# Kernel optimization log

Hardware: AMD Instinct MI355X
Metric: run time of the kernel (lower is better)

## Reference

```python
"""Hybrid decoder layer with parallel head groups (Hymba-style integration).

One pre-RMSNorm, one combined input projection whose output columns are partitioned
between two token mixers that read the same normalised input:
  A: causal sliding-window grouped-query attention (window 128) with learned per-head
     attention sinks (gpt-oss style), banded 128-query blocks.
  B: causal dilated sliding-window attention (LongNet mixture of dilations): every B head
     evaluates the (window, dilation) patterns (128,1), (512,4), (2048,16). Keys at
     distances 0, d, 2d, ..., window are gathered by stride (sequence regrouped into
     stride-d subsequences) and the three pattern outputs are combined with weights
     proportional to their softmax denominators.
Both mixers use QK-norm and partial rotary (first quarter of head dims, theta 5e5).
Head-group outputs are concatenated and mapped by one output projection, followed by a
pre-RMSNorm squared-ReLU MLP.

Inputs:  x (BATCH, SEQ, D_MODEL) float32, positions (BATCH, SEQ) int32, per-layer
         parameters stacked on a leading DEPTH axis.
Output:  (BATCH, SEQ, D_MODEL).
"""
import jax, jax.numpy as jnp
from jax import lax

D_MODEL = 1024
BATCH = 32
SEQ = 2048
DEPTH = 1

HEAD_DIM = 64
N_HEADS_A = 8
N_KV_HEADS_A = 2
GROUP_A = N_HEADS_A // N_KV_HEADS_A
N_HEADS_B = 8
WINDOW_A = 128
DILATED_PATTERNS = ((128, 1), (512, 4), (2048, 16))
ROPE_THETA = 500000.0
ROPE_DIM = HEAD_DIM // 4
D_FF = 4 * D_MODEL
BLOCK = 128
EPS = 1e-6

WIDTH_QA = N_HEADS_A * HEAD_DIM
WIDTH_KA = N_KV_HEADS_A * HEAD_DIM
WIDTH_B = N_HEADS_B * HEAD_DIM
MIX_WIDTH = WIDTH_QA + WIDTH_B
PROJ_WIDTH = WIDTH_QA + 2 * WIDTH_KA + 3 * WIDTH_B
SPLITS = (WIDTH_QA,
          WIDTH_QA + WIDTH_KA,
          WIDTH_QA + 2 * WIDTH_KA,
          WIDTH_QA + 2 * WIDTH_KA + WIDTH_B,
          WIDTH_QA + 2 * WIDTH_KA + 2 * WIDTH_B)


def rms_norm(t, gain):
    t32 = t.astype(jnp.float32)
    y = t32 * lax.rsqrt(jnp.mean(t32 * t32, axis=-1, keepdims=True) + EPS)
    return (y * gain.astype(jnp.float32)).astype(t.dtype)


def rope_tables(positions):
    inv_freq = ROPE_THETA ** (-(jnp.arange(0, ROPE_DIM, 2, dtype=jnp.float32) / ROPE_DIM))
    ang = positions.astype(jnp.float32)[..., None] * inv_freq
    return jnp.cos(ang)[:, :, None, :], jnp.sin(ang)[:, :, None, :]


def apply_partial_rope(t, cos, sin):
    rot = t[..., :ROPE_DIM].astype(jnp.float32)
    x1, x2 = rot[..., :ROPE_DIM // 2], rot[..., ROPE_DIM // 2:]
    r = jnp.concatenate([x1 * cos - x2 * sin, x2 * cos + x1 * sin], axis=-1)
    return jnp.concatenate([r.astype(t.dtype), t[..., ROPE_DIM:]], axis=-1)


def banded_attention(q, k, v, max_dist, sinks=None):
    """Causal banded attention: query t sees keys s with 0 <= t - s <= max_dist (<= BLOCK).
    q (N, L, Hkv, G, D); k, v (N, L, Hkv, D); sinks (Hkv, G) or None.
    Returns out (N, L, Hkv, G, D) and log-sum-exp of scores (N, L, Hkv, G) (sink excluded)."""
    n, L, hkv, g, dh = q.shape
    nb = -(-L // BLOCK)
    pad = nb * BLOCK - L
    q = jnp.pad(q, ((0, 0), (0, pad), (0, 0), (0, 0), (0, 0)))
    kv_pad = ((0, 0), (BLOCK, pad), (0, 0), (0, 0))
    kb = jnp.pad(k, kv_pad).reshape(n, nb + 1, BLOCK, hkv, dh)
    vb = jnp.pad(v, kv_pad).reshape(n, nb + 1, BLOCK, hkv, dh)
    kw = jnp.concatenate([kb[:, :-1], kb[:, 1:]], axis=2)
    vw = jnp.concatenate([vb[:, :-1], vb[:, 1:]], axis=2)
    qb = q.reshape(n, nb, BLOCK, hkv, g, dh)
    s = jnp.einsum('nbqhgd,nbkhd->nbhgqk', qb, kw,
                   preferred_element_type=jnp.float32) * (dh ** -0.5)
    qi = jnp.arange(BLOCK)[:, None]
    kj = jnp.arange(2 * BLOCK)[None, :]
    dist = BLOCK + qi - kj
    band = (dist >= 0) & (dist <= max_dist)
    blk = jnp.arange(nb)[:, None, None]
    mask = band[None] & ((blk > 0) | (kj[None] >= BLOCK))
    s = jnp.where(mask[:, None, None], s, -jnp.inf)
    m = jnp.max(s, axis=-1)
    if sinks is not None:
        sink = sinks.astype(jnp.float32)[:, :, None]
        m = jnp.maximum(m, sink)
    p = jnp.exp(s - m[..., None])
    den = jnp.sum(p, axis=-1)
    lse = m + jnp.log(den)
    if sinks is not None:
        den = den + jnp.exp(sink - m)
    p = p / den[..., None]
    o = jnp.einsum('nbhgqk,nbkhd->nbqhgd', p.astype(v.dtype), vw)
    o = o.reshape(n, nb * BLOCK, hkv, g, dh)[:, :L]
    lse = jnp.transpose(lse, (0, 1, 4, 2, 3)).reshape(n, nb * BLOCK, hkv, g)[:, :L]
    return o, lse


def dilated_attention(q, k, v):
    """Causal LongNet-style mixture of dilated sliding windows. q, k, v (B, S, H, D)."""
    b, s, h, dh = q.shape
    outs, lses = [], []
    for window, dil in DILATED_PATTERNS:
        sub = s // dil
        def to_sub(t):
            return t.reshape(b, sub, dil, h, dh).transpose(0, 2, 1, 3, 4).reshape(b * dil, sub, h, dh)
        o, lse = banded_attention(to_sub(q)[:, :, :, None], to_sub(k), to_sub(v), window // dil)
        outs.append(o[:, :, :, 0].reshape(b, dil, sub, h, dh).transpose(0, 2, 1, 3, 4).reshape(b, s, h, dh))
        lses.append(lse[..., 0].reshape(b, dil, sub, h).transpose(0, 2, 1, 3).reshape(b, s, h))
    wts = jax.nn.softmax(jnp.stack(lses, axis=0), axis=0)
    out = sum(wts[i][..., None] * outs[i].astype(jnp.float32) for i in range(len(outs)))
    return out.astype(q.dtype)


def setup_inputs(seed: int = 0) -> dict:
    key = jax.random.key(seed)
    ks = jax.random.split(key, 14)
    f32 = jnp.float32
    x = jax.random.normal(ks[0], (BATCH, SEQ, D_MODEL), f32)
    offsets = jax.random.randint(ks[1], (BATCH, 1), 0, 4096, dtype=jnp.int32)
    positions = offsets + jnp.arange(SEQ, dtype=jnp.int32)[None, :]
    gain = lambda k, n: 1.0 + 0.1 * jax.random.normal(k, (DEPTH, n), f32)
    return {
        "x": x,
        "positions": positions,
        "attn_norm_gain": gain(ks[2], D_MODEL),
        "w_in": jax.random.normal(ks[3], (DEPTH, D_MODEL, PROJ_WIDTH), f32) * D_MODEL ** -0.5,
        "q_norm_a": gain(ks[4], HEAD_DIM),
        "k_norm_a": gain(ks[5], HEAD_DIM),
        "sinks_a": 0.5 * jax.random.normal(ks[6], (DEPTH, N_HEADS_A), f32),
        "q_norm_b": gain(ks[7], HEAD_DIM),
        "k_norm_b": gain(ks[8], HEAD_DIM),
        "w_out": jax.random.normal(ks[9], (DEPTH, MIX_WIDTH, D_MODEL), f32) * MIX_WIDTH ** -0.5,
        "mlp_norm_gain": gain(ks[10], D_MODEL),
        "w_up": jax.random.normal(ks[11], (DEPTH, D_MODEL, D_FF), f32) * D_MODEL ** -0.5,
        "w_down": jax.random.normal(ks[12], (DEPTH, D_FF, D_MODEL), f32) * D_FF ** -0.5,
    }


def reference(x, positions, attn_norm_gain, w_in, q_norm_a, k_norm_a, sinks_a,
              q_norm_b, k_norm_b, w_out, mlp_norm_gain, w_up, w_down):
    b, s, _ = x.shape
    cos, sin = rope_tables(positions)
    h = x
    for layer in range(DEPTH):
        hn = rms_norm(h, attn_norm_gain[layer])
        proj = hn @ w_in[layer]
        qa, ka, va, qb, kb, vb = jnp.split(proj, SPLITS, axis=-1)
        qa = qa.reshape(b, s, N_HEADS_A, HEAD_DIM)
        ka = ka.reshape(b, s, N_KV_HEADS_A, HEAD_DIM)
        va = va.reshape(b, s, N_KV_HEADS_A, HEAD_DIM)
        qb = qb.reshape(b, s, N_HEADS_B, HEAD_DIM)
        kb = kb.reshape(b, s, N_HEADS_B, HEAD_DIM)
        vb = vb.reshape(b, s, N_HEADS_B, HEAD_DIM)
        qa = apply_partial_rope(rms_norm(qa, q_norm_a[layer]), cos, sin)
        ka = apply_partial_rope(rms_norm(ka, k_norm_a[layer]), cos, sin)
        qb = apply_partial_rope(rms_norm(qb, q_norm_b[layer]), cos, sin)
        kb = apply_partial_rope(rms_norm(kb, k_norm_b[layer]), cos, sin)
        oa, _ = banded_attention(qa.reshape(b, s, N_KV_HEADS_A, GROUP_A, HEAD_DIM), ka, va,
                                 WINDOW_A - 1, sinks_a[layer].reshape(N_KV_HEADS_A, GROUP_A))
        ob = dilated_attention(qb, kb, vb)
        mix = jnp.concatenate([oa.reshape(b, s, WIDTH_QA), ob.reshape(b, s, WIDTH_B)], axis=-1)
        h = h + mix @ w_out[layer]
        hn = rms_norm(h, mlp_norm_gain[layer])
        h = h + jnp.square(jax.nn.relu(hn @ w_up[layer])) @ w_down[layer]
    return h
```

## Files before the change

kernel.hip:

```cpp
#include <hip/hip_runtime.h>
#include <cstdio>
#include <cstdint>

#ifndef MK_N_LAUNCHES
#define MK_N_LAUNCHES 1
#endif
#ifndef REPEAT_MASK
#define REPEAT_MASK 0
#endif
#define REP(k) for (int rep_ = 0; rep_ < 1 + ((REPEAT_MASK >> (k)) & 1); ++rep_)

namespace pg8 {
#define PG8_LAS __attribute__((address_space(3)))
typedef unsigned short bf16_t;
typedef short bf16x8 __attribute__((ext_vector_type(8)));
typedef float f32x4 __attribute__((ext_vector_type(4)));
typedef unsigned u32x4 __attribute__((ext_vector_type(4)));
constexpr int BM = 256, BK = 64, HALF = 128, HTB = HALF * BK * 2  , STAGE_BYTES = 8 * HTB, NXCD = 8, WGM = 8;

__host__ __device__ __forceinline__ int lds_byte(int r, int c) { const int st = (r >> 4) * 2 + (c >> 5), rr = r & 15, cc = c & 31, ob = rr * 64 + cc * 2; return st * 1024 + (ob ^ (((ob >> 9) & 1) << 5)); }
__host__ __device__ __forceinline__ void stage_rc(int b, int& R, int& C) { const int st = b / 1024, sb = b % 1024, swz = sb ^ (((sb >> 9) & 1) << 5); R = (st >> 1) * 16 + swz / 64; C = (st & 1) * 32 + (swz % 64) / 2; }
__host__ __device__ __forceinline__ int perm32(int rho) { const int n = rho >> 4, i = rho & 15; return 8 * (i >> 2) + 4 * n + (i & 3); }

struct Unit { int pm, pn; };
struct Gemm { const bf16_t* A; const bf16_t* Bt; int M, N, K; };

struct StaticOrder {
    int nM, nN, nwg, G, c;
    __host__ __device__ void init(int M, int N, int G_, int c_) { nM = M / BM; nN = N / BM; nwg = nM * nN; G = G_; c = c_; }
    __host__ __device__ bool next(int i, Unit& u) const {
        const long L = (long)i * G + c; if (L >= nwg) return false;
        int wgid = (int)L; { const int q = nwg / NXCD, r = nwg % NXCD, xcd = wgid % NXCD, off = wgid / NXCD; wgid = (xcd < r ? xcd * (q + 1) : r * (q + 1) + (xcd - r) * q) + off; }
        const int nig = WGM * nN, gid = wgid / nig, fm = gid * WGM, gsz = (nM - fm) < WGM ? (nM - fm) : WGM;
        u.pm = fm + ((wgid % nig) % gsz); u.pn = (wgid % nig) / gsz; return true;
    }
};

__device__ __forceinline__ unsigned cvt_pk_bf16(float lo, float hi) { unsigned r; asm volatile("v_cvt_pk_bf16_f32 %0, %1, %2" : "=v"(r) : "v"(lo), "v"(hi)); return r; }

constexpr float QK_EPS = 1e-6f;
constexpr float C2 = 0.125f * 1.4426950408889634f;

struct EpiQKV {
    bf16_t* O; int ldc; const float* gqa; const float* gka; const float* gqb; const float* gkb; const float* rope;
    __device__ __forceinline__ void operator()(const f32x4 (&acc)[2][2][4][2], const Unit& u, int wr, int wc, int fr, int fq) const {
        const int pn = u.pn; int mode = 0; const float* g = gqa;
        if (pn < 2) { mode = 1; g = gqa; } else if (pn == 2) { if (wc < 2) { mode = 2; g = gka; } } else if (pn < 5) { mode = 1; g = gqb; } else if (pn < 7) { mode = 2; g = gkb; }
        const int row0 = u.pm * BM + wr * 64 + fr, col0 = pn * BM + wc * 64 + 8 * fq;
        if (mode == 0) {
#pragma unroll
            for (int ai = 0; ai < 2; ++ai)
#pragma unroll
                for (int m = 0; m < 4; ++m) { bf16_t* rowp = O + (size_t)(row0 + ai * HALF + m * 16) * ldc + col0;
#pragma unroll
                    for (int bj = 0; bj < 2; ++bj) { const f32x4 v0 = acc[ai][bj][m][0], v1 = acc[ai][bj][m][1]; u32x4 w;
                        w.x = cvt_pk_bf16(v0[0], v0[1]); w.y = cvt_pk_bf16(v0[2], v0[3]); w.z = cvt_pk_bf16(v1[0], v1[1]); w.w = cvt_pk_bf16(v1[2], v1[3]);
                        *(u32x4*)(rowp + bj * 32) = w; } }
            return;
        }
        f32x4 gv[2][2];
#pragma unroll
        for (int bj = 0; bj < 2; ++bj)
#pragma unroll
            for (int n = 0; n < 2; ++n) gv[bj][n] = *(const f32x4*)(g + 32 * bj + 8 * fq + 4 * n);
        const float sc = (mode == 1) ? C2 : 1.0f;
        const float sgn = (fq == 0) ? -1.0f : 1.0f;
#pragma unroll
        for (int ai = 0; ai < 2; ++ai)
#pragma unroll
            for (int m = 0; m < 4; ++m) {
                const int row = row0 + ai * HALF + m * 16;
                float ss = 0.f;
#pragma unroll
                for (int bj = 0; bj < 2; ++bj)
#pragma unroll
                    for (int n = 0; n < 2; ++n) { const f32x4 x = acc[ai][bj][m][n]; ss += (x[0] * x[0] + x[1] * x[1]) + (x[2] * x[2] + x[3] * x[3]); }
                ss += __shfl_xor(ss, 16); ss += __shfl_xor(ss, 32);
                const float rs = __builtin_amdgcn_rsqf(ss * (1.0f / 64.0f) + QK_EPS);
                f32x4 y[2][2];
#pragma unroll
                for (int bj = 0; bj < 2; ++bj)
#pragma unroll
                    for (int n = 0; n < 2; ++n) y[bj][n] = acc[ai][bj][m][n] * rs * gv[bj][n];
                const f32x4 c0 = *(const f32x4*)(rope + (size_t)row * 16), c1 = *(const f32x4*)(rope + (size_t)row * 16 + 4);
                const f32x4 s0 = *(const f32x4*)(rope + (size_t)row * 16 + 8), s1 = *(const f32x4*)(rope + (size_t)row * 16 + 12);
                f32x4 p0, p1;
#pragma unroll
                for (int e = 0; e < 4; ++e) { p0[e] = __shfl_xor(y[0][0][e], 16); p1[e] = __shfl_xor(y[0][1][e], 16); }
                if (fq < 2) { y[0][0] = y[0][0] * c0 + p0 * s0 * sgn; y[0][1] = y[0][1] * c1 + p1 * s1 * sgn; }
                bf16_t* rowp = O + (size_t)row * ldc + col0;
#pragma unroll
// ... 397 lines not shown
#pragma unroll
        for (int c = 0; c < 4; ++c) wm[c] = seg1 ? wg[c] : 0.0f;
        if (cls == 1) {
#pragma unroll
            for (int r = 0; r < 16; ++r) p[r] = (1.0f + wm[r & 3]) * __builtin_amdgcn_exp2f(S[r]);
        } else if (cls == 2) {
#pragma unroll
            for (int r = 0; r < 16; ++r) p[r] = wm[r & 3] * __builtin_amdgcn_exp2f(S[r]);
        } else {
#pragma unroll
            for (int r = 0; r < 16; ++r) { const int dp = Dt - ((r & 3) + 8 * (r >> 2));
                const float w = (((unsigned)dp <= (unsigned)maxd) ? 1.0f : 0.0f) + ((dp >= 0) ? wm[r & 3] : 0.0f);
                p[r] = w * __builtin_amdgcn_exp2f(S[r]); }
        }
        float ls = 0.f;
#pragma unroll
        for (int r = 0; r < 16; ++r) ls += p[r];
        lsum += ls;
        a_bf16x8 pb0, pb1;
        { v4u w0, w1; w0.x = a_cvtpk(p[0], p[1]); w0.y = a_cvtpk(p[2], p[3]); w0.z = a_cvtpk(p[4], p[5]); w0.w = a_cvtpk(p[6], p[7]);
          w1.x = a_cvtpk(p[8], p[9]); w1.y = a_cvtpk(p[10], p[11]); w1.z = a_cvtpk(p[12], p[13]); w1.w = a_cvtpk(p[14], p[15]);
          pb0 = __builtin_bit_cast(a_bf16x8, w0); pb1 = __builtin_bit_cast(a_bf16x8, w1); }
        {
            a_s16x4 lo, hi;
#define ATT_VF (a_bf16x8){lo[0], lo[1], lo[2], lo[3], hi[0], hi[1], hi[2], hi[3]}
            lo = a_vtr(tra);               hi = a_vtr(tra + 512);               o0 = __builtin_amdgcn_mfma_f32_32x32x16_bf16(ATT_VF, pb0, o0, 0, 0, 0);
            lo = a_vtr(tra + 1024);        hi = a_vtr(tra + 1024 + 512);        o0 = __builtin_amdgcn_mfma_f32_32x32x16_bf16(ATT_VF, pb1, o0, 0, 0, 0);
            lo = a_vtr(tra + 2048);        hi = a_vtr(tra + 2048 + 512);        o1 = __builtin_amdgcn_mfma_f32_32x32x16_bf16(ATT_VF, pb0, o1, 0, 0, 0);
            lo = a_vtr(tra + 2048 + 1024); hi = a_vtr(tra + 2048 + 1024 + 512); o1 = __builtin_amdgcn_mfma_f32_32x32x16_bf16(ATT_VF, pb1, o1, 0, 0, 0);
#undef ATT_VF
        }
    }
#undef ATT_LOAD
    const float ltot = lsum + __shfl_xor(lsum, 32) + T.sinkterm;
    const float rl = 1.0f / ltot;
    LAS unsigned char* stg = wl + ATT_STG;
#pragma unroll
    for (int g = 0; g < 4; ++g) {
        typedef unsigned u32x2_t __attribute__((ext_vector_type(2)));
        u32x2_t a, b2;
        a.x = a_cvtpk(o0[4 * g] * rl, o0[4 * g + 1] * rl); a.y = a_cvtpk(o0[4 * g + 2] * rl, o0[4 * g + 3] * rl);
        b2.x = a_cvtpk(o1[4 * g] * rl, o1[4 * g + 1] * rl); b2.y = a_cvtpk(o1[4 * g + 2] * rl, o1[4 * g + 3] * rl);
        *(LAS u32x2_t*)(stg + i * ATT_STG_PITCH + (8 * g + 4 * hh) * 2) = a;
        *(LAS u32x2_t*)(stg + i * ATT_STG_PITCH + (32 + 8 * g + 4 * hh) * 2) = b2;
    }
#pragma unroll
    for (int jj = 0; jj < 4; ++jj) { const int row = jj * 8 + (lane >> 3), ch = lane & 7;
        const v4u v = *(LAS const v4u*)(stg + row * ATT_STG_PITCH + ch * 16);
        *(v4u*)(MIX + (size_t)(T.orow0 + row * T.ors) * D + T.ocol + ch * 8) = v; }
}

__device__ __forceinline__ void attn_phase(const bf16* PROJ, bf16* MIX, const float* gqa, const float* gka, const float* gqb, const float* gkb, const float* sinks, LAS unsigned char* lds, int vcu, int G, int wave, int lane) {
    const float mqa = wave_max(__builtin_fabsf(gqa[lane])), mka = wave_max(__builtin_fabsf(gka[lane])), mqb = wave_max(__builtin_fabsf(gqb[lane])), mkb = wave_max(__builtin_fabsf(gkb[lane]));
    const float shiftA = pg8::C2 * 64.f * mqa * mka, shiftB = pg8::C2 * 64.f * mqb * mkb;
    LAS unsigned char* wl = lds + wave * ATT_WLDS;
    for (int v = vcu; v < BATCH * 8; v += G) {
        const int b = v >> 3, h = v & 7, rowb = b * SEQ;
        for (int k = 0; k < 16; ++k) {
            AttnTask T;
            if (k < 8) {
                const int r = wave & 3, half = wave >> 2, pr = 2 * (k >> 1) + half, c = (k & 1) ? 15 - pr : pr;
                T.qrow0 = rowb + 128 * c + r; T.qrs = 4; T.qcol = COL_QB + h * 64; T.kcol = COL_KB + h * 64; T.vcol = COL_VB + h * 64;
                T.n1 = c + 1; T.row1 = rowb + r; T.D01 = 32 * c;
                T.kt2lo = (c == 0) ? 4 : 0; T.kt2hi = 8; T.row2 = rowb + 128 * c - 128; T.D02 = 128 + r; T.qstep2 = 4; T.maxd2 = 128;
                T.orow0 = T.qrow0; T.ors = 4; T.ocol = 512 + h * 64; T.shift = shiftB; T.sinkterm = 0.f;
            } else {
                const int c = wave + 8 * (k - 8);
                T.qrow0 = rowb + 32 * c; T.qrs = 1; T.qcol = COL_QA + h * 64; T.kcol = COL_KA + (h >> 2) * 64; T.vcol = COL_VA + (h >> 2) * 64;
                T.n1 = 0; T.row1 = rowb; T.D01 = 0;
                T.kt2lo = (c < 4) ? 4 - c : 0; T.kt2hi = 5; T.row2 = rowb + 32 * c - 128; T.D02 = 128; T.qstep2 = 1; T.maxd2 = 127;
                T.orow0 = T.qrow0; T.ors = 1; T.ocol = h * 64; T.shift = shiftA; T.sinkterm = __builtin_amdgcn_exp2f(sinks[h] * 1.4426950408889634f - shiftA);
            }
            attn_task(PROJ, MIX, wl, lane, T);
        }
    }
}


constexpr int A2_SLOT = 32768, A2_STG = 98304, A2_STG_W = 4608, A2_NROUNDS = 72 + 23;
struct RIter { int ph, p, k; };
__device__ __forceinline__ void ri_next(RIter& it) { it.k++; const int n = (it.ph == 0) ? 2 * it.p + 2 : ((it.p == 0) ? 2 : 3); if (it.k == n) { it.k = 0; it.p++; if (it.p == 8) { it.p = 0; it.ph++; } } }
__device__ __forceinline__ int ri_blk(const RIter& it) { return (it.ph == 0) ? it.k : ((it.p == 0) ? it.k : 2 * it.p - 1 + it.k); }

__device__ __forceinline__ void attn_phase2(const bf16* __restrict__ PROJ, bf16* __restrict__ MIX, const float* gqa, const float* gka, const float* gqb, const float* gkb, const float* sinks,
                                            LAS unsigned char* lds, int vcu, int G, int wave, int lane) {
    const float mqa = wave_max(__builtin_fabsf(gqa[lane])), mka = wave_max(__builtin_fabsf(gka[lane])), mqb = wave_max(__builtin_fabsf(gqb[lane])), mkb = wave_max(__builtin_fabsf(gkb[lane]));
    const float shiftA = pg8::C2 * 64.f * mqa * mka, shiftB = pg8::C2 * 64.f * mqb * mkb;
    const int i = lane & 31, hh = lane >> 5, r = wave & 3, grp = wave >> 2;
    unsigned offK[2], offV[2];
#pragma unroll
    for (int j = 0; j < 2; ++j) { const int n = 2 * wave + j, slot = 8 * n + (lane >> 3), cp = lane & 7;
        const int rk = slot ^ ((slot >> 4) & 3), ch = cp ^ ((slot >> 1) & 7); offK[j] = (unsigned)(rk * NPROJ + ch * 8);
        const int rv = slot ^ ((slot >> 2) & 3), dh = (cp >> 2) ^ ((slot >> 1) & 1); offV[j] = (unsigned)(rv * NPROJ + dh * 32 + (cp & 3) * 8); }
    int k1off[4], v1off[8], v2off[8];
    { const int rho = 4 * i + r, slot = rho ^ ((rho >> 4) & 3), sw = (slot >> 1) & 7;
#pragma unroll
      for (int s = 0; s < 4; ++s) k1off[s] = slot * 128 + (((2 * s + hh) ^ sw) * 16); }
    { const int q4 = (lane & 15) >> 2, g = (lane >> 4) & 1, pp = lane & 3;
#pragma unroll
      for (int x = 0; x < 8; ++x) { const int dh = x >> 2, sp = (x >> 1) & 1, e = x & 1, kk = 16 * sp + 8 * e + 4 * hh + q4;
          { const int rho = 4 * kk + r, slot = rho ^ ((rho >> 2) & 3); v1off[x] = 16384 + slot * 128 + ((dh ^ ((slot >> 1) & 1)) * 64) + g * 32 + pp * 8; }
          { const int rho = kk, slot = rho ^ ((rho >> 2) & 3); v2off[x] = 16384 + slot * 128 + ((dh ^ ((slot >> 1) & 1)) * 64) + g * 32 + pp * 8; } } }
    const int xe = i ^ (i >> 4), xo = i ^ (2 | (i >> 4));
    float wg[4];
#pragma unroll
    for (int c = 0; c < 4; ++c) wg[c] = ((i & 3) == c) ? 1.0f : 0.0f;
    LAS unsigned char* stg = lds + A2_STG + wave * A2_STG_W;
#define A2_WAIT_V(n) asm volatile("s_waitcnt vmcnt(" #n ")" ::: "memory")
    for (int v = vcu; v < BATCH * 8; v += G) {
        const int b = v >> 3, h = v & 7, rowb = b * SEQ;
        const float sinkterm = __builtin_amdgcn_exp2f(sinks[h] * 1.4426950408889634f - shiftA);
#define A2_ISSUE(it, sl) do { const int blk_ = ri_blk(it); const bf16* kb_ = PROJ + (size_t)(rowb + 128 * blk_) * NPROJ + ((it).ph == 0 ? COL_KB + h * 64 : COL_KA + (h >> 2) * 64); \
        const bf16* vb_ = PROJ + (size_t)(rowb + 128 * blk_) * NPROJ + ((it).ph == 0 ? COL_VB + h * 64 : COL_VA + (h >> 2) * 64); \
        _Pragma("unroll") for (int j_ = 0; j_ < 2; ++j_) { \
            __builtin_amdgcn_global_load_lds((const unsigned*)(kb_ + offK[j_]), (LAS unsigned*)(lds + (sl) * A2_SLOT + (2 * wave + j_) * 1024), 16, 0, 0); \
            __builtin_amdgcn_global_load_lds((const unsigned*)(vb_ + offV[j_]), (LAS unsigned*)(lds + (sl) * A2_SLOT + 16384 + (2 * wave + j_) * 1024), 16, 0, 0); } } while (0)
        RIter cons = {0, 0, 0}, iss = {0, 0, 0};
        A2_ISSUE(iss, 0); ri_next(iss); A2_ISSUE(iss, 1); ri_next(iss);
        int slot = 0, islot = 2;
        a_bf16x8 qf[4]; a_f32x16 o0 = {}, o1 = {}; float lsum = 0.f;
#pragma unroll
        for (int s = 0; s < 4; ++s) qf[s] = (a_bf16x8){0, 0, 0, 0, 0, 0, 0, 0};
        for (int round = 0; round < A2_NROUNDS; ++round) {
            if (round + 1 < A2_NROUNDS) A2_WAIT_V(4); else A2_WAIT_V(0);
            __builtin_amdgcn_s_barrier(); asm volatile("" ::: "memory");
            if (iss.ph < 2) { A2_ISSUE(iss, islot); ri_next(iss); }
            islot = (islot == 2) ? 0 : islot + 1;
            const bool isB = cons.ph == 0;
            const int cw = isB ? 2 * cons.p + grp : 8 * cons.p + wave;
            const int blk = ri_blk(cons);
            const int nr = isB ? 2 * cons.p + 2 : ((cons.p == 0) ? 2 : 3);
            const bool first = cons.k == 0, last = isB ? (blk == cw) : (cons.k == nr - 1);
            const int qrow0 = isB ? rowb + 128 * cw + r : rowb + 32 * cw, qrs = isB ? 4 : 1;
            if (first) {
                const bf16* qp = PROJ + (size_t)(qrow0 + i * qrs) * NPROJ + (isB ? COL_QB : COL_QA) + h * 64 + 8 * hh;
#pragma unroll
                for (int s = 0; s < 4; ++s) qf[s] = *(const a_bf16x8*)(qp + 16 * s);
                o0 = (a_f32x16){}; o1 = (a_f32x16){}; lsum = 0.f;
            }
            const float shift = isB ? shiftB : shiftA;
            int tlo, thi;
            if (isB) { tlo = (blk <= cw) ? 0 : 5; thi = (blk <= cw) ? ((blk >= cw - 1) ? 5 : 1) : 5; }
            else { const int t0 = 4 * blk; tlo = 1 + ((cw - 4 - t0) > 0 ? (cw - 4 - t0) : 0); thi = 1 + ((cw - t0 + 1) < 4 ? (cw - t0 + 1) : 4); if (thi < tlo) thi = tlo; }
            LAS unsigned char* sb = lds + slot * A2_SLOT;
            for (int tt = tlo; tt < thi; ++tt) {
                const bool seg1 = (tt == 0); const int t2 = tt - 1;
                int D0, qst, maxd;
                if (isB) { if (seg1) { D0 = 32 * (cw - blk); qst = 1; maxd = 128; } else { D0 = 128 + r - 32 * (((blk == cw) ? 4 : 0) + t2); qst = 4; maxd = 128; } }
                else { D0 = 32 * (cw - (4 * blk + t2)); qst = 1; maxd = 127; }
                const int Dt = D0 + qst * i - 4 * hh;
                const int dpmin = D0 - 31, dpmax = D0 + 31 * qst;
                const int cls = (dpmin >= 0 && dpmax <= maxd) ? 1 : (dpmin > maxd ? 2 : 0);
                int ka[4], va[8];
                { const int x = (t2 & 1) ? xo : xe, sw = (x >> 1) & 7, base = t2 * 4096 + x * 128;
#pragma unroll
                  for (int s = 0; s < 4; ++s) ka[s] = seg1 ? k1off[s] : base + (((2 * s + hh) ^ sw) * 16);
#pragma unroll
                  for (int x8 = 0; x8 < 8; ++x8) va[x8] = seg1 ? v1off[x8] : v2off[x8] + t2 * 4096; }
                a_f32x16 S;
#pragma unroll
                for (int q = 0; q < 16; ++q) S[q] = -shift;
#pragma unroll
                for (int s = 0; s < 4; ++s) { const a_bf16x8 kf = *(LAS const a_bf16x8*)(sb + ka[s]); S = __builtin_amdgcn_mfma_f32_32x32x16_bf16(kf, qf[s], S, 0, 0, 0); }
                float p[16], wm[4];
#pragma unroll
                for (int c = 0; c < 4; ++c) wm[c] = seg1 ? wg[c] : 0.0f;
                if (cls == 1) {
#pragma unroll
                    for (int q = 0; q < 16; ++q) p[q] = (1.0f + wm[q & 3]) * __builtin_amdgcn_exp2f(S[q]);
                } else if (cls == 2) {
#pragma unroll
                    for (int q = 0; q < 16; ++q) p[q] = wm[q & 3] * __builtin_amdgcn_exp2f(S[q]);
                } else {
#pragma unroll
                    for (int q = 0; q < 16; ++q) { const int dp = Dt - ((q & 3) + 8 * (q >> 2));
                        const float w = (((unsigned)dp <= (unsigned)maxd) ? 1.0f : 0.0f) + ((dp >= 0) ? wm[q & 3] : 0.0f);
                        p[q] = w * __builtin_amdgcn_exp2f(S[q]); }
                }
                float ls = 0.f;
#pragma unroll
                for (int q = 0; q < 16; ++q) ls += p[q];
                lsum += ls;
                a_bf16x8 pb0, pb1;
                { v4u w0, w1; w0.x = a_cvtpk(p[0], p[1]); w0.y = a_cvtpk(p[2], p[3]); w0.z = a_cvtpk(p[4], p[5]); w0.w = a_cvtpk(p[6], p[7]);
                  w1.x = a_cvtpk(p[8], p[9]); w1.y = a_cvtpk(p[10], p[11]); w1.z = a_cvtpk(p[12], p[13]); w1.w = a_cvtpk(p[14], p[15]);
                  pb0 = __builtin_bit_cast(a_bf16x8, w0); pb1 = __builtin_bit_cast(a_bf16x8, w1); }
                { a_s16x4 lo, hi;
#define A2_VF (a_bf16x8){lo[0], lo[1], lo[2], lo[3], hi[0], hi[1], hi[2], hi[3]}
                  lo = a_vtr(sb + va[0]); hi = a_vtr(sb + va[1]); o0 = __builtin_amdgcn_mfma_f32_32x32x16_bf16(A2_VF, pb0, o0, 0, 0, 0);
                  lo = a_vtr(sb + va[2]); hi = a_vtr(sb + va[3]); o0 = __builtin_amdgcn_mfma_f32_32x32x16_bf16(A2_VF, pb1, o0, 0, 0, 0);
                  lo = a_vtr(sb + va[4]); hi = a_vtr(sb + va[5]); o1 = __builtin_amdgcn_mfma_f32_32x32x16_bf16(A2_VF, pb0, o1, 0, 0, 0);
                  lo = a_vtr(sb + va[6]); hi = a_vtr(sb + va[7]); o1 = __builtin_amdgcn_mfma_f32_32x32x16_bf16(A2_VF, pb1, o1, 0, 0, 0);
#undef A2_VF
                }
            }
            if (last) {
                const float ltot = lsum + __shfl_xor(lsum, 32) + (isB ? 0.f : sinkterm);
                const float rl = 1.0f / ltot;
#pragma unroll
                for (int g = 0; g < 4; ++g) {
                    typedef unsigned u32x2_t __attribute__((ext_vector_type(2)));
                    u32x2_t a, b2;
                    a.x = a_cvtpk(o0[4 * g] * rl, o0[4 * g + 1] * rl); a.y = a_cvtpk(o0[4 * g + 2] * rl, o0[4 * g + 3] * rl);
                    b2.x = a_cvtpk(o1[4 * g] * rl, o1[4 * g + 1] * rl); b2.y = a_cvtpk(o1[4 * g + 2] * rl, o1[4 * g + 3] * rl);
                    *(LAS u32x2_t*)(stg + i * ATT_STG_PITCH + (8 * g + 4 * hh) * 2) = a;
                    *(LAS u32x2_t*)(stg + i * ATT_STG_PITCH + (32 + 8 * g + 4 * hh) * 2) = b2;
                }
                const int ocol = isB ? 512 + h * 64 : h * 64;
#pragma unroll
                for (int jj = 0; jj < 4; ++jj) { const int row = jj * 8 + (lane >> 3), ch = lane & 7;
                    const v4u vv = *(LAS const v4u*)(stg + row * ATT_STG_PITCH + ch * 16);
                    *(v4u*)(MIX + (size_t)(qrow0 + row * qrs) * D + ocol + ch * 8) = vv; }
            }
            slot = (slot == 2) ? 0 : slot + 1; ri_next(cons);
        }
        A2_WAIT_V(0); __builtin_amdgcn_s_barrier(); asm volatile("" ::: "memory");
#undef A2_ISSUE
    }
#undef A2_WAIT_V
}

struct Args { const float* in[13]; float* out; unsigned char* ws; int ph_lo, ph_hi, li, pad; };
__global__ void __launch_bounds__(NWAVES * 64, 2) hymba_fwd(Args args) {
    extern __shared__ __attribute__((aligned(16))) unsigned char lds[];
    LAS unsigned char* L = (LAS unsigned char*)lds;
    volatile LAS unsigned* MISC = (volatile LAS unsigned*)(L + MISC_OFF);
    const int tid = threadIdx.x, lane = tid & 63, wave = __builtin_amdgcn_readfirstlane(tid >> 6);
    const int G = gridDim.x; const int bx = blockIdx.x; const int vcu = (G % 8 == 0) ? (bx % 8) * (G / 8) + bx / 8 : bx;
    unsigned char* ws = args.ws;
    gu32* ctl = (gu32*)(ws + WS_CTL);
    const float* x = args.in[0]; const int* positions = (const int*)args.in[1]; const float* g_attn = args.in[2]; const float* w_in = args.in[3];
    const float* gqa = args.in[4]; const float* gka = args.in[5]; const float* sinks = args.in[6]; const float* gqb = args.in[7]; const float* gkb = args.in[8];
    const float* w_out = args.in[9]; const float* g_mlp = args.in[10]; const float* w_up = args.in[11]; const float* w_dn = args.in[12];
    float* out = args.out;
    bf16* Win_t = (bf16*)(ws + WS_WIN); bf16* Wout_t = (bf16*)(ws + WS_WOUT); bf16* Wup_t = (bf16*)(ws + WS_WUP); bf16* Wdn_t = (bf16*)(ws + WS_WDN);
    float* rope = (float*)(ws + WS_ROPE); float* ssp = (float*)(ws + WS_SS);
    bf16* XN = (bf16*)(ws + WS_XN); bf16* PROJ = (bf16*)(ws + WS_PROJ); bf16* MIXB = (bf16*)(ws + WS_MIX); bf16* HID = (bf16*)(ws + WS_HID);
    for (int u = tid; u < (LDS_BYTES - LDSCTL_OFF) / 4; u += NWAVES * 64) ((LAS unsigned*)(L + LDSCTL_OFF))[u] = 0u;
    __syncthreads();
    const int bli = (N_LAUNCHES == PER_PHASE) ? 0 : args.li;
    XcdBarrier bar; bar.bar = (unsigned*)(ctl + CW_BAR) + bli * XCD_BAR_WORDS; bar.x = 0; bar.st = nullptr;
    if (N_LAUNCHES != PER_PHASE) bar = xcd_barrier_post((unsigned*)(ctl + CW_BAR) + bli * XCD_BAR_WORDS, MISC + 8);
#define GRID_BAR(seam) do { if (N_LAUNCHES == PER_PHASE) { if (tid == 0) __hip_atomic_store(ctl + CW_TMO, 0xBADBA0u | (unsigned)(seam), RLX_AGENT); } else { xcd_barrier(bar); } } while (0)
    const int lo = args.ph_lo, hi = args.ph_hi;
#define IN(k) (lo <= (k) && (k) < hi)
#define BOTH(k) (IN(k) && IN((k) + 1))

    if (IN(0)) { REP(0) {
        LAS float* scr = (LAS float*)(L + RING_OFF + wave * 16384);
        const int gw = vcu * NWAVES + wave, NGW = G * NWAVES;
        constexpr int I_IN = (D / 64) * (NPROJ / 32), I_OUT = (D / 64) * (D / 32), I_UP = (D / 64) * (FF / 32), I_DN = (FF / 64) * (D / 32);
        constexpr int NITEMS = I_IN + I_OUT + I_UP + I_DN;
        for (int it = gw; it < NITEMS; it += NGW) {
            int r = it;
            if (r < I_IN) { p0_transpose_item(w_in, D, NPROJ, Win_t, nullptr, scr, r, lane); continue; } r -= I_IN;
            if (r < I_OUT) { p0_transpose_item(w_out, D, D, Wout_t, nullptr, scr, r, lane); continue; } r -= I_OUT;
            if (r < I_UP) { p0_transpose_item(w_up, D, FF, Wup_t, g_mlp, scr, r, lane); continue; } r -= I_UP;
            p0_transpose_item(w_dn, FF, D, Wdn_t, nullptr, scr, r, lane);
        }
        for (int m = gw; m < M; m += NGW) rms_row_to_bf16(x + (size_t)m * D, g_attn, XN + (size_t)m * D, lane);
        for (int it = gw * 64 + lane; it < M * 8; it += NGW * 64) {
            const int m = it >> 3, i = it & 7;
            const float inv_freq = (i == 0) ? 1.0f : (i == 1) ? 0.193922743f : (i == 2) ? 0.0376060307f : (i == 3) ? 0.00729266461f : (i == 4) ? 0.00141421356f : (i == 5) ? 0.000274248188f : (i == 6) ? 5.3182961e-05f : 1.03133862e-05f;
            const float ang = (float)positions[m] * inv_freq;
            double rev = (double)ang * 0.15915494309189535; rev -= __builtin_floor(rev);
            const float rf = (float)rev;
            rope[(size_t)m * 16 + i] = __builtin_amdgcn_cosf(rf); rope[(size_t)m * 16 + 8 + i] = __builtin_amdgcn_sinf(rf);
        }
        }
        if (BOTH(0)) GRID_BAR(0);
    }
    if (IN(1)) {
        pg8::Gemm g{XN, Win_t, M, NPROJ, D}; pg8::StaticOrder S; S.init(M, NPROJ, G, (int)blockIdx.x);
        pg8::EpiQKV E{PROJ, NPROJ, gqa, gka, gqb, gkb, rope};
        REP(1) pg8::gemm_phase<pg8::EpiQKV, pg8::StaticOrder, true>(L + RING_OFF, g, S, E);
        if (BOTH(1)) GRID_BAR(1);
    }
    if (IN(2)) {
#if defined(NAIVE_ATTN)
        attn_naive(PROJ, MIXB, gqa, gka, gqb, gkb, sinks, vcu * (NWAVES * 64) + tid, G * NWAVES * 64);
#else
#if defined(ATTN_V1)
        REP(2) attn_phase(PROJ, MIXB, gqa, gka, gqb, gkb, sinks, L + RING_OFF, vcu, G, wave, lane);
#else
        REP(2) attn_phase2(PROJ, MIXB, gqa, gka, gqb, gkb, sinks, L + RING_OFF, vcu, G, wave, lane);
#endif
#endif
        if (BOTH(2)) GRID_BAR(2);
    }
    if (IN(3)) {
        pg8::Gemm g{MIXB, Wout_t, M, D, D}; pg8::StaticOrder S; S.init(M, D, G, (int)blockIdx.x);
        pg8::EpiOut E{x, out, XN, ssp, D};
        REP(3) pg8::gemm_phase<pg8::EpiOut, pg8::StaticOrder, true>(L + RING_OFF, g, S, E);
        if (BOTH(3)) GRID_BAR(3);
    }
    if (IN(4)) {
        pg8::Gemm g{XN, Wup_t, M, FF, D}; pg8::StaticOrder S; S.init(M, FF, G, (int)blockIdx.x);
        pg8::EpiUp E{ssp, HID, FF, 1.0f / D, RMS_EPS};
        REP(4) pg8::gemm_phase<pg8::EpiUp, pg8::StaticOrder, true>(L + RING_OFF, g, S, E);
        if (BOTH(4)) GRID_BAR(4);
    }
    if (IN(5)) {
        pg8::Gemm g{HID, Wdn_t, M, D, FF}; pg8::StaticOrder S; S.init(M, D, G, (int)blockIdx.x);
        pg8::EpiDown E{out, D};
        pg8::gemm_phase<pg8::EpiDown, pg8::StaticOrder, true>(L + RING_OFF, g, S, E);
    }
#undef IN
#undef BOTH
}

extern "C" void kernel_launch(void* const* d_in, const int* in_sizes, int n_in, void* d_out, int out_size, void* d_ws, size_t ws_size, hipStream_t stream) {
    static int grid = 0;
    if (grid == 0) {
        if (n_in != 13 || in_sizes[0] != M * D || out_size != M * D || ws_size < WS_END) { fprintf(stderr, "kernel_launch: shape/workspace mismatch (n_in %d in0 %d out %d ws %zu); nothing launched\n", n_in, n_in > 0 ? in_sizes[0] : -1, out_size, ws_size); grid = -1; return; }
        int dev = 0, cus = 0, per_cu = 0;
        if (hipGetDevice(&dev) != hipSuccess || hipDeviceGetAttribute(&cus, hipDeviceAttributeMultiprocessorCount, dev) != hipSuccess) { fprintf(stderr, "kernel_launch: device query failed\n"); grid = -1; return; }
        if (hipFuncSetAttribute((const void*)hymba_fwd, hipFuncAttributeMaxDynamicSharedMemorySize, LDS_BYTES) != hipSuccess) { fprintf(stderr, "kernel_launch: hipFuncSetAttribute failed\n"); grid = -1; return; }
        if (hipOccupancyMaxActiveBlocksPerMultiprocessor(&per_cu, (const void*)hymba_fwd, NWAVES * 64, LDS_BYTES) != hipSuccess || per_cu < 1)
            fprintf(stderr, "kernel_launch: note: occupancy query reports %d workgroups per CU\n", per_cu);
        (void)hipGetLastError();
        grid = cus;
    }
    if (grid < 0) return;
    if (hipMemsetAsync((char*)d_ws + WS_CTL, 0, CTL_ZERO_BYTES, stream) != hipSuccess) { fprintf(stderr, "kernel_launch: hipMemsetAsync failed\n"); return; }
    Args a{};
    for (int i = 0; i < 13; ++i) a.in[i] = (const float*)d_in[i];
    a.out = (float*)d_out; a.ws = (unsigned char*)d_ws;
    static_assert(N_LAUNCHES == 1 || N_LAUNCHES == PER_PHASE, "MK_N_LAUNCHES must be 1 or 6");
    for (int li = 0; li < N_LAUNCHES; ++li) {
        a.ph_lo = (N_LAUNCHES == PER_PHASE) ? li : 0; a.ph_hi = (N_LAUNCHES == PER_PHASE) ? li + 1 : PER_PHASE; a.li = li;
        hipLaunchKernelGGL(hymba_fwd, dim3(grid), dim3(NWAVES * 64), LDS_BYTES, stream, a);
        const hipError_t le = hipPeekAtLastError();
        if (le != hipSuccess) { fprintf(stderr, "kernel_launch: launch %d failed: %s\n", li, hipGetErrorName(le)); break; }
    }
}
```

Before: 1.879 ms.

## Fold masks and dilation weights into MFMA accumulator init in attention phase

Restructures the attention inner loop so the per-element mask and the segment-1 pattern weights are carried in the initial accumulator of the QK MFMA chain (zeros, -inf, or log-weight constants), instead of multiplying by weights after exp2. The global softmax shift is removed, so exp2 runs directly on raw scores. The segment-1 path is split out with precomputed K/V offsets, and probe modes are added to skip loads or stores. Dropping the shift risks overflow if scores are large, and encoding the dilation weight as an additive constant instead of a factor may change numerics.

```diff
diff --git a/kernel.hip b/kernel.hip
--- a/kernel.hip
+++ b/kernel.hip
@@ -7,6 +7,9 @@
 #endif
 #ifndef REPEAT_MASK
 #define REPEAT_MASK 0
+#endif
+#ifndef PROBE_MODE
+#define PROBE_MODE 0
 #endif
 #define REP(k) for (int rep_ = 0; rep_ < 1 + ((REPEAT_MASK >> (k)) & 1); ++rep_)
 
@@ -570,41 +573,56 @@
 __device__ __forceinline__ void ri_next(RIter& it) { it.k++; const int n = (it.ph == 0) ? 2 * it.p + 2 : ((it.p == 0) ? 2 : 3); if (it.k == n) { it.k = 0; it.p++; if (it.p == 8) { it.p = 0; it.ph++; } } }
 __device__ __forceinline__ int ri_blk(const RIter& it) { return (it.ph == 0) ? it.k : ((it.p == 0) ? it.k : 2 * it.p - 1 + it.k); }
 
-__device__ __forceinline__ void attn_phase2(const bf16* __restrict__ PROJ, bf16* __restrict__ MIX, const float* gqa, const float* gka, const float* gqb, const float* gkb, const float* sinks,
-                                            LAS unsigned char* lds, int vcu, int G, int wave, int lane) {
-    const float mqa = wave_max(__builtin_fabsf(gqa[lane])), mka = wave_max(__builtin_fabsf(gka[lane])), mqb = wave_max(__builtin_fabsf(gqb[lane])), mkb = wave_max(__builtin_fabsf(gkb[lane]));
-    const float shiftA = pg8::C2 * 64.f * mqa * mka, shiftB = pg8::C2 * 64.f * mqb * mkb;
+__device__ __forceinline__ void attn_phase2(const bf16* __restrict__ PROJ, bf16* __restrict__ MIX, const float* sinks,
+                                            LAS unsigned char* lds, int vcu, int G, int wave, int lane, const int mode) {
     const int i = lane & 31, hh = lane >> 5, r = wave & 3, grp = wave >> 2;
+    const float NINF = -__builtin_inff();
     unsigned offK[2], offV[2];
 #pragma unroll
     for (int j = 0; j < 2; ++j) { const int n = 2 * wave + j, slot = 8 * n + (lane >> 3), cp = lane & 7;
         const int rk = slot ^ ((slot >> 4) & 3), ch = cp ^ ((slot >> 1) & 7); offK[j] = (unsigned)(rk * NPROJ + ch * 8);
         const int rv = slot ^ ((slot >> 2) & 3), dh = (cp >> 2) ^ ((slot >> 1) & 1); offV[j] = (unsigned)(rv * NPROJ + dh * 32 + (cp & 3) * 8); }
-    int k1off[4], v1off[8], v2off[8];
+    int k1[4], ke[4], ko[4], v1[2], v2[4];
     { const int rho = 4 * i + r, slot = rho ^ ((rho >> 4) & 3), sw = (slot >> 1) & 7;
 #pragma unroll
-      for (int s = 0; s < 4; ++s) k1off[s] = slot * 128 + (((2 * s + hh) ^ sw) * 16); }
+      for (int s = 0; s < 4; ++s) k1[s] = slot * 128 + (((2 * s + hh) ^ sw) * 16); }
+    { const int xe = i ^ (i >> 4), xo = i ^ (2 | (i >> 4));
+#pragma unroll
+      for (int s = 0; s < 4; ++s) { ke[s] = xe * 128 + (((2 * s + hh) ^ ((xe >> 1) & 7)) * 16); ko[s] = xo * 128 + (((2 * s + hh) ^ ((xo >> 1) & 7)) * 16); } }
     { const int q4 = (lane & 15) >> 2, g = (lane >> 4) & 1, pp = lane & 3;
 #pragma unroll
-      for (int x = 0; x < 8; ++x) { const int dh = x >> 2, sp = (x >> 1) & 1, e = x & 1, kk = 16 * sp + 8 * e + 4 * hh + q4;
-          { const int rho = 4 * kk + r, slot = rho ^ ((rho >> 2) & 3); v1off[x] = 16384 + slot * 128 + ((dh ^ ((slot >> 1) & 1)) * 64) + g * 32 + pp * 8; }
-          { const int rho = kk, slot = rho ^ ((rho >> 2) & 3); v2off[x] = 16384 + slot * 128 + ((dh ^ ((slot >> 1) & 1)) * 64) + g * 32 + pp * 8; } } }
-    const int xe = i ^ (i >> 4), xo = i ^ (2 | (i >> 4));
-    float wg[4];
-#pragma unroll
-    for (int c = 0; c < 4; ++c) wg[c] = ((i & 3) == c) ? 1.0f : 0.0f;
+      for (int dh = 0; dh < 2; ++dh) { const int sl = 16 * hh + 4 * q4 + (r ^ q4); v1[dh] = 16384 + sl * 128 + ((dh ^ ((sl >> 1) & 1)) * 64) + g * 32 + pp * 8; }
+#pragma unroll
+      for (int x = 0; x < 4; ++x) { const int dh = x >> 1, e = x & 1, kk = 8 * e + 4 * hh + q4, sl = kk ^ ((kk >> 2) & 3); v2[x] = 16384 + sl * 128 + ((dh ^ ((sl >> 1) & 1)) * 64) + g * 32 + pp * 8; } }
+    a_f32x16 c1F, c1R;
+#pragma unroll
+    for (int q = 0; q < 16; ++q) { const bool mt = ((q & 3) == (i & 3)); c1F[q] = mt ? 1.0f : 0.0f; c1R[q] = mt ? 0.0f : NINF; }
     LAS unsigned char* stg = lds + A2_STG + wave * A2_STG_W;
 #define A2_WAIT_V(n) asm volatile("s_waitcnt vmcnt(" #n ")" ::: "memory")
+#define A2_OFFQ(q) (((q) & 3) + 8 * ((q) >> 2))
+#define A2_CHAIN(S, C, KA) do { a_bf16x8 kf0_ = *(LAS const a_bf16x8*)(lds + (KA)[0]), kf1_ = *(LAS const a_bf16x8*)(lds + (KA)[1]), kf2_ = *(LAS const a_bf16x8*)(lds + (KA)[2]), kf3_ = *(LAS const a_bf16x8*)(lds + (KA)[3]); \
+        S = __builtin_amdgcn_mfma_f32_32x32x16_bf16(kf0_, qf[0], C, 0, 0, 0); S = __builtin_amdgcn_mfma_f32_32x32x16_bf16(kf1_, qf[1], S, 0, 0, 0); \
+        S = __builtin_amdgcn_mfma_f32_32x32x16_bf16(kf2_, qf[2], S, 0, 0, 0); S = __builtin_amdgcn_mfma_f32_32x32x16_bf16(kf3_, qf[3], S, 0, 0, 0); } while (0)
+#define A2_TAIL(S, VA) do { float p_[16]; _Pragma("unroll") for (int q = 0; q < 16; ++q) p_[q] = __builtin_amdgcn_exp2f(S[q]); \
+        lsum += ((p_[0] + p_[1]) + (p_[2] + p_[3])) + ((p_[4] + p_[5]) + (p_[6] + p_[7])) + (((p_[8] + p_[9]) + (p_[10] + p_[11])) + ((p_[12] + p_[13]) + (p_[14] + p_[15]))); \
+        a_bf16x8 pb0_, pb1_; { v4u w0_, w1_; w0_.x = a_cvtpk(p_[0], p_[1]); w0_.y = a_cvtpk(p_[2], p_[3]); w0_.z = a_cvtpk(p_[4], p_[5]); w0_.w = a_cvtpk(p_[6], p_[7]); \
+          w1_.x = a_cvtpk(p_[8], p_[9]); w1_.y = a_cvtpk(p_[10], p_[11]); w1_.z = a_cvtpk(p_[12], p_[13]); w1_.w = a_cvtpk(p_[14], p_[15]); \
+          pb0_ = __builtin_bit_cast(a_bf16x8, w0_); pb1_ = __builtin_bit_cast(a_bf16x8, w1_); } \
+        a_s16x4 lo_, hi_; \
+        lo_ = a_vtr(lds + VA(0, 0, 0)); hi_ = a_vtr(lds + VA(0, 0, 1)); o0 = __builtin_amdgcn_mfma_f32_32x32x16_bf16((a_bf16x8){lo_[0], lo_[1], lo_[2], lo_[3], hi_[0], hi_[1], hi_[2], hi_[3]}, pb0_, o0, 0, 0, 0); \
+        lo_ = a_vtr(lds + VA(0, 1, 0)); hi_ = a_vtr(lds + VA(0, 1, 1)); o0 = __builtin_amdgcn_mfma_f32_32x32x16_bf16((a_bf16x8){lo_[0], lo_[1], lo_[2], lo_[3], hi_[0], hi_[1], hi_[2], hi_[3]}, pb1_, o0, 0, 0, 0); \
+        lo_ = a_vtr(lds + VA(1, 0, 0)); hi_ = a_vtr(lds + VA(1, 0, 1)); o1 = __builtin_amdgcn_mfma_f32_32x32x16_bf16((a_bf16x8){lo_[0], lo_[1], lo_[2], lo_[3], hi_[0], hi_[1], hi_[2], hi_[3]}, pb0_, o1, 0, 0, 0); \
+        lo_ = a_vtr(lds + VA(1, 1, 0)); hi_ = a_vtr(lds + VA(1, 1, 1)); o1 = __builtin_amdgcn_mfma_f32_32x32x16_bf16((a_bf16x8){lo_[0], lo_[1], lo_[2], lo_[3], hi_[0], hi_[1], hi_[2], hi_[3]}, pb1_, o1, 0, 0, 0); } while (0)
     for (int v = vcu; v < BATCH * 8; v += G) {
         const int b = v >> 3, h = v & 7, rowb = b * SEQ;
-        const float sinkterm = __builtin_amdgcn_exp2f(sinks[h] * 1.4426950408889634f - shiftA);
+        const float sinkterm = __builtin_amdgcn_exp2f(sinks[h] * 1.4426950408889634f);
 #define A2_ISSUE(it, sl) do { const int blk_ = ri_blk(it); const bf16* kb_ = PROJ + (size_t)(rowb + 128 * blk_) * NPROJ + ((it).ph == 0 ? COL_KB + h * 64 : COL_KA + (h >> 2) * 64); \
         const bf16* vb_ = PROJ + (size_t)(rowb + 128 * blk_) * NPROJ + ((it).ph == 0 ? COL_VB + h * 64 : COL_VA + (h >> 2) * 64); \
         _Pragma("unroll") for (int j_ = 0; j_ < 2; ++j_) { \
             __builtin_amdgcn_global_load_lds((const unsigned*)(kb_ + offK[j_]), (LAS unsigned*)(lds + (sl) * A2_SLOT + (2 * wave + j_) * 1024), 16, 0, 0); \
             __builtin_amdgcn_global_load_lds((const unsigned*)(vb_ + offV[j_]), (LAS unsigned*)(lds + (sl) * A2_SLOT + 16384 + (2 * wave + j_) * 1024), 16, 0, 0); } } while (0)
         RIter cons = {0, 0, 0}, iss = {0, 0, 0};
-        A2_ISSUE(iss, 0); ri_next(iss); A2_ISSUE(iss, 1); ri_next(iss);
+        if (mode != 2) A2_ISSUE(iss, 0); ri_next(iss); if (mode != 2) A2_ISSUE(iss, 1); ri_next(iss);
         int slot = 0, islot = 2;
         a_bf16x8 qf[4]; a_f32x16 o0 = {}, o1 = {}; float lsum = 0.f;
 #pragma unroll
@@ -612,7 +630,7 @@
         for (int round = 0; round < A2_NROUNDS; ++round) {
             if (round + 1 < A2_NROUNDS) A2_WAIT_V(4); else A2_WAIT_V(0);
             __builtin_amdgcn_s_barrier(); asm volatile("" ::: "memory");
-            if (iss.ph < 2) { A2_ISSUE(iss, islot); ri_next(iss); }
+            if (iss.ph < 2) { if (mode != 2) A2_ISSUE(iss, islot); ri_next(iss); }
             islot = (islot == 2) ? 0 : islot + 1;
             const bool isB = cons.ph == 0;
             const int cw = isB ? 2 * cons.p + grp : 8 * cons.p + wave;
@@ -620,69 +638,68 @@
             const int nr = isB ? 2 * cons.p + 2 : ((cons.p == 0) ? 2 : 3);
             const bool first = cons.k == 0, last = isB ? (blk == cw) : (cons.k == nr - 1);
             const int qrow0 = isB ? rowb + 128 * cw + r : rowb + 32 * cw, qrs = isB ? 4 : 1;
-            if (first) {
+            if (first && mode != 1) {
                 const bf16* qp = PROJ + (size_t)(qrow0 + i * qrs) * NPROJ + (isB ? COL_QB : COL_QA) + h * 64 + 8 * hh;
 #pragma unroll
                 for (int s = 0; s < 4; ++s) qf[s] = *(const a_bf16x8*)(qp + 16 * s);
+#pragma unroll
+                for (int s = 0; s < 4; ++s) asm volatile("" : "+v"(qf[s]));
                 o0 = (a_f32x16){}; o1 = (a_f32x16){}; lsum = 0.f;
             }
-            const float shift = isB ? shiftB : shiftA;
-            int tlo, thi;
-            if (isB) { tlo = (blk <= cw) ? 0 : 5; thi = (blk <= cw) ? ((blk >= cw - 1) ? 5 : 1) : 5; }
-            else { const int t0 = 4 * blk; tlo = 1 + ((cw - 4 - t0) > 0 ? (cw - 4 - t0) : 0); thi = 1 + ((cw - t0 + 1) < 4 ? (cw - t0 + 1) : 4); if (thi < tlo) thi = tlo; }
-            LAS unsigned char* sb = lds + slot * A2_SLOT;
-            for (int tt = tlo; tt < thi; ++tt) {
-                const bool seg1 = (tt == 0); const int t2 = tt - 1;
-                int D0, qst, maxd;
-                if (isB) { if (seg1) { D0 = 32 * (cw - blk); qst = 1; maxd = 128; } else { D0 = 128 + r - 32 * (((blk == cw) ? 4 : 0) + t2); qst = 4; maxd = 128; } }
-                else { D0 = 32 * (cw - (4 * blk + t2)); qst = 1; maxd = 127; }
+            const int sbo = slot * A2_SLOT;
+            if (mode != 1) {
+            if (isB && blk <= cw) {
+                const int d = cw - blk;
+                int ka[4];
+#pragma unroll
+                for (int s = 0; s < 4; ++s) ka[s] = k1[s] + sbo;
+                a_f32x16 S;
+                if (d >= 5) { A2_CHAIN(S, c1R, ka); }
+                else if (d >= 1 && d <= 3) { A2_CHAIN(S, c1F, ka); }
+                else { const int Dt = 32 * d + i - 4 * hh; a_f32x16 C;
+                    if (d == 0) {
+#pragma unroll
+                        for (int q = 0; q < 16; ++q) C[q] = (A2_OFFQ(q) <= Dt) ? c1F[q] : NINF;
+                    } else {
+#pragma unroll
+                        for (int q = 0; q < 16; ++q) C[q] = (A2_OFFQ(q) >= Dt - 128) ? c1F[q] : c1R[q];
+                    }
+                    A2_CHAIN(S, C, ka); }
+                const int vb0 = v1[0] + sbo, vb1 = v1[1] + sbo;
+#define A2_VA1(dh, sp, e) (((dh) ? vb1 : vb0) + (sp) * 8192 + (e) * 4096)
+                A2_TAIL(S, A2_VA1);
+#undef A2_VA1
+            }
+            int t2lo, t2hi;
+            if (isB) { t2lo = 0; t2hi = (blk == cw || blk == cw - 1) ? 4 : 0; }
+            else { const int t0 = 4 * blk; t2lo = (cw - 4 - t0) > 0 ? (cw - 4 - t0) : 0; t2hi = (cw - t0 + 1) < 4 ? (cw - t0 + 1) : 4; }
+            for (int t2 = t2lo; t2 < t2hi; ++t2) {
+                const int tbo = sbo + t2 * 4096;
+                int ka[4];
+#pragma unroll
+                for (int s = 0; s < 4; ++s) ka[s] = ((t2 & 1) ? ko[s] : ke[s]) + tbo;
+                int D0, qst, maxd, kind;
+                if (isB) { const int kt2 = ((blk == cw) ? 4 : 0) + t2; D0 = 128 + r - 32 * kt2; qst = 4; maxd = 128; kind = (kt2 < 4) ? 1 : 2; }
+                else { D0 = 32 * (cw - (4 * blk + t2)); qst = 1; maxd = 127; kind = (D0 == 128) ? 1 : ((D0 == 0) ? 2 : 0); }
                 const int Dt = D0 + qst * i - 4 * hh;
-                const int dpmin = D0 - 31, dpmax = D0 + 31 * qst;
-                const int cls = (dpmin >= 0 && dpmax <= maxd) ? 1 : (dpmin > maxd ? 2 : 0);
-                int ka[4], va[8];
-                { const int x = (t2 & 1) ? xo : xe, sw = (x >> 1) & 7, base = t2 * 4096 + x * 128;
-#pragma unroll
-                  for (int s = 0; s < 4; ++s) ka[s] = seg1 ? k1off[s] : base + (((2 * s + hh) ^ sw) * 16);
-#pragma unroll
-                  for (int x8 = 0; x8 < 8; ++x8) va[x8] = seg1 ? v1off[x8] : v2off[x8] + t2 * 4096; }
                 a_f32x16 S;
-#pragma unroll
-                for (int q = 0; q < 16; ++q) S[q] = -shift;
-#pragma unroll
-                for (int s = 0; s < 4; ++s) { const a_bf16x8 kf = *(LAS const a_bf16x8*)(sb + ka[s]); S = __builtin_amdgcn_mfma_f32_32x32x16_bf16(kf, qf[s], S, 0, 0, 0); }
-                float p[16], wm[4];
-#pragma unroll
-                for (int c = 0; c < 4; ++c) wm[c] = seg1 ? wg[c] : 0.0f;
-                if (cls == 1) {
-#pragma unroll
-                    for (int q = 0; q < 16; ++q) p[q] = (1.0f + wm[q & 3]) * __builtin_amdgcn_exp2f(S[q]);
-                } else if (cls == 2) {
-#pragma unroll
-                    for (int q = 0; q < 16; ++q) p[q] = wm[q & 3] * __builtin_amdgcn_exp2f(S[q]);
-                } else {
-#pragma unroll
-                    for (int q = 0; q < 16; ++q) { const int dp = Dt - ((q & 3) + 8 * (q >> 2));
-                        const float w = (((unsigned)dp <= (unsigned)maxd) ? 1.0f : 0.0f) + ((dp >= 0) ? wm[q & 3] : 0.0f);
-                        p[q] = w * __builtin_amdgcn_exp2f(S[q]); }
-                }
-                float ls = 0.f;
-#pragma unroll
-                for (int q = 0; q < 16; ++q) ls += p[q];
-                lsum += ls;
-                a_bf16x8 pb0, pb1;
-                { v4u w0, w1; w0.x = a_cvtpk(p[0], p[1]); w0.y = a_cvtpk(p[2], p[3]); w0.z = a_cvtpk(p[4], p[5]); w0.w = a_cvtpk(p[6], p[7]);
-                  w1.x = a_cvtpk(p[8], p[9]); w1.y = a_cvtpk(p[10], p[11]); w1.z = a_cvtpk(p[12], p[13]); w1.w = a_cvtpk(p[14], p[15]);
-                  pb0 = __builtin_bit_cast(a_bf16x8, w0); pb1 = __builtin_bit_cast(a_bf16x8, w1); }
-                { a_s16x4 lo, hi;
-#define A2_VF (a_bf16x8){lo[0], lo[1], lo[2], lo[3], hi[0], hi[1], hi[2], hi[3]}
-                  lo = a_vtr(sb + va[0]); hi = a_vtr(sb + va[1]); o0 = __builtin_amdgcn_mfma_f32_32x32x16_bf16(A2_VF, pb0, o0, 0, 0, 0);
-                  lo = a_vtr(sb + va[2]); hi = a_vtr(sb + va[3]); o0 = __builtin_amdgcn_mfma_f32_32x32x16_bf16(A2_VF, pb1, o0, 0, 0, 0);
-                  lo = a_vtr(sb + va[4]); hi = a_vtr(sb + va[5]); o1 = __builtin_amdgcn_mfma_f32_32x32x16_bf16(A2_VF, pb0, o1, 0, 0, 0);
-                  lo = a_vtr(sb + va[6]); hi = a_vtr(sb + va[7]); o1 = __builtin_amdgcn_mfma_f32_32x32x16_bf16(A2_VF, pb1, o1, 0, 0, 0);
-#undef A2_VF
-                }
-            }
-            if (last) {
+                if (kind == 0) { a_f32x16 Z = {}; A2_CHAIN(S, Z, ka); }
+                else { a_f32x16 C;
+                    if (kind == 1) {
+#pragma unroll
+                        for (int q = 0; q < 16; ++q) C[q] = (A2_OFFQ(q) >= Dt - maxd) ? 0.0f : NINF;
+                    } else {
+#pragma unroll
+                        for (int q = 0; q < 16; ++q) C[q] = (A2_OFFQ(q) <= Dt) ? 0.0f : NINF;
+                    }
+                    A2_CHAIN(S, C, ka); }
+                const int vx0 = v2[0] + tbo, vx1 = v2[1] + tbo, vx2 = v2[2] + tbo, vx3 = v2[3] + tbo;
+#define A2_VA2(dh, sp, e) (((dh) ? ((e) ? vx3 : vx2) : ((e) ? vx1 : vx0)) + (sp) * 2048)
+                A2_TAIL(S, A2_VA2);
+#undef A2_VA2
+            }
+            }
+            if (last && mode != 1) {
                 const float ltot = lsum + __shfl_xor(lsum, 32) + (isB ? 0.f : sinkterm);
                 const float rl = 1.0f / ltot;
 #pragma unroll
@@ -698,7 +715,7 @@
 #pragma unroll
                 for (int jj = 0; jj < 4; ++jj) { const int row = jj * 8 + (lane >> 3), ch = lane & 7;
                     const v4u vv = *(LAS const v4u*)(stg + row * ATT_STG_PITCH + ch * 16);
-                    *(v4u*)(MIX + (size_t)(qrow0 + row * qrs) * D + ocol + ch * 8) = vv; }
+                    if (mode == 0) *(v4u*)(MIX + (size_t)(qrow0 + row * qrs) * D + ocol + ch * 8) = vv; else asm volatile("" :: "v"(vv)); }
             }
             slot = (slot == 2) ? 0 : slot + 1; ri_next(cons);
         }
@@ -706,6 +723,9 @@
 #undef A2_ISSUE
     }
 #undef A2_WAIT_V
+#undef A2_OFFQ
+#undef A2_CHAIN
+#undef A2_TAIL
 }
 
 struct Args { const float* in[13]; float* out; unsigned char* ws; int ph_lo, ph_hi, li, pad; };
@@ -771,7 +791,7 @@
 #if defined(ATTN_V1)
         REP(2) attn_phase(PROJ, MIXB, gqa, gka, gqb, gkb, sinks, L + RING_OFF, vcu, G, wave, lane);
 #else
-        REP(2) attn_phase2(PROJ, MIXB, gqa, gka, gqb, gkb, sinks, L + RING_OFF, vcu, G, wave, lane);
+        REP(2) attn_phase2(PROJ, MIXB, sinks, L + RING_OFF, vcu, G, wave, lane, rep_ == 0 ? 0 : PROBE_MODE);
 #endif
 #endif
         if (BOTH(2)) GRID_BAR(2);
```

After: 1.803 ms. 1.04x faster.
